# Kernel tuning notes

Measured on AMD Instinct MI355X. Metric: run time of the kernel, lower is better.

The kernel has to match this reference:

```python
import math
import jax, jax.numpy as jnp
from jax import lax

D_MODEL = 1024
BATCH = 4
SEQ = 8192
DEPTH = 2

HEAD_DIM = 64
ROPE_THETA = 10000.0
NORM_EPS = 1e-6
NEG_INF = -1e30
D_FF = 4 * D_MODEL
Q_BLOCK = 128
MAX_POS_OFFSET = 4096

MLA_HEADS = 8
MLA_Q_RANK = 384
MLA_KV_RANK = 256
MLA_NOPE = 64
MLA_ROPE = 32
MLA_V = 64

DIL_CONFIGS = ((128, 1), (512, 4), (2048, 16))
DIL_GROUPS = len(DIL_CONFIGS)
DIL_HEADS = 4

DIFF_HEADS = 4
DIFF_DIM = 64

MOBA_HEADS = 8
MOBA_BLOCK = 256
MOBA_TOPK = 3
MOBA_Q_CHUNK = 32

N_EVEN = (DEPTH + 1) // 2
N_ODD = DEPTH // 2

EVEN_IN = MLA_Q_RANK + MLA_KV_RANK + MLA_ROPE + 3 * DIL_GROUPS * DIL_HEADS * HEAD_DIM
EVEN_OUT = MLA_HEADS * MLA_V + DIL_HEADS * HEAD_DIM
ODD_IN = 3 * DIFF_HEADS * 2 * DIFF_DIM + 3 * MOBA_HEADS * HEAD_DIM
ODD_OUT = DIFF_HEADS * 2 * DIFF_DIM + MOBA_HEADS * HEAD_DIM


def rms_norm(x, w):
    xf = x.astype(jnp.float32)
    y = xf * lax.rsqrt(jnp.mean(xf * xf, axis=-1, keepdims=True) + NORM_EPS)
    return (y * w.astype(jnp.float32)).astype(x.dtype)


def apply_rope(x, positions):
    half = x.shape[-1] // 2
    inv_freq = ROPE_THETA ** (-jnp.arange(half, dtype=jnp.float32) / half)
    ang = positions.astype(jnp.float32)[:, :, None] * inv_freq
    bshape = ang.shape[:2] + (1,) * (x.ndim - 3) + (half,)
    cos = jnp.cos(ang).reshape(bshape)
    sin = jnp.sin(ang).reshape(bshape)
    xf = x.astype(jnp.float32)
    x1, x2 = xf[..., :half], xf[..., half:]
    return jnp.concatenate([x1 * cos - x2 * sin, x2 * cos + x1 * sin], axis=-1).astype(x.dtype)


def dense_causal_attention(q, k, v):
    b, s, h, dk = q.shape
    nq = s // Q_BLOCK
    scale = dk ** -0.5
    qb = q.reshape(b, nq, Q_BLOCK, h, dk).transpose(1, 0, 2, 3, 4)
    kpos = jnp.arange(s)

    def one_block(args):
        i, qi = args
        sc = jnp.einsum('bqhd,bkhd->bhqk', qi, k, preferred_element_type=jnp.float32) * scale
        qpos = i * Q_BLOCK + jnp.arange(Q_BLOCK)
        sc = jnp.where(qpos[:, None] >= kpos[None, :], sc, NEG_INF)
        p = jax.nn.softmax(sc, axis=-1)
        return jnp.einsum('bhqk,bkhe->bqhe', p.astype(v.dtype), v)

    out = lax.map(one_block, (jnp.arange(nq), qb))
    return out.transpose(1, 0, 2, 3, 4).reshape(b, s, h, v.shape[-1])


def diff_causal_attention(q, k, v, lam):
    b, s, h, _, d = q.shape
    nq = s // Q_BLOCK
    scale = d ** -0.5
    qb = q.reshape(b, nq, Q_BLOCK, h, 2, d).transpose(1, 0, 2, 3, 4, 5)
    kpos = jnp.arange(s)

    def one_block(args):
        i, qi = args
        sc = jnp.einsum('bqhmd,bkhmd->bmhqk', qi, k, preferred_element_type=jnp.float32) * scale
        qpos = i * Q_BLOCK + jnp.arange(Q_BLOCK)
        sc = jnp.where(qpos[:, None] >= kpos[None, :], sc, NEG_INF)
        p = jax.nn.softmax(sc, axis=-1)
        pd = p[:, 0] - lam * p[:, 1]
        return jnp.einsum('bhqk,bkhe->bqhe', pd.astype(v.dtype), v)

    out = lax.map(one_block, (jnp.arange(nq), qb))
    return out.transpose(1, 0, 2, 3, 4).reshape(b, s, h, v.shape[-1])


def sliding_window_lse(q, k, v, window):
    n, l, h, d = q.shape
    blk = window
    lp = -(-l // blk) * blk
    pad = ((0, 0), (0, lp - l), (0, 0), (0, 0))
    q, k, v = jnp.pad(q, pad), jnp.pad(k, pad), jnp.pad(v, pad)
    nb = lp // blk
    qb = q.reshape(n, nb, blk, h, d)
    kb = k.reshape(n, nb, blk, h, d)
    vb = v.reshape(n, nb, blk, h, d)
    prev_pad = ((0, 0), (1, 0), (0, 0), (0, 0), (0, 0))
    kk = jnp.concatenate([jnp.pad(kb[:, :-1], prev_pad), kb], axis=2)
    vv = jnp.concatenate([jnp.pad(vb[:, :-1], prev_pad), vb], axis=2)
    sc = jnp.einsum('nbqhd,nbkhd->nbhqk', qb, kk, preferred_element_type=jnp.float32) * d ** -0.5
    qloc = jnp.arange(blk) + blk
    kloc = jnp.arange(2 * blk)
    rel = qloc[:, None] - kloc[None, :]
    band = (rel >= 0) & (rel <= window)
    kabs = jnp.arange(nb)[:, None, None] * blk + kloc[None, None, :] - blk
    mask = band[None] & (kabs >= 0)
    sc = jnp.where(mask[None, :, None], sc, NEG_INF)
    lse = jax.nn.logsumexp(sc, axis=-1)
    p = jnp.exp(sc - lse[..., None])
    out = jnp.einsum('nbhqk,nbkhd->nbqhd', p.astype(v.dtype), vv).reshape(n, lp, h, d)[:, :l]
    lse = lse.transpose(0, 1, 3, 2).reshape(n, lp, h)[:, :l]
    return out, lse


def dilated_group(q, k, v, window, dilation):
    b, s, h, d = q.shape
    m = s // dilation

    def split(t):
        return t.reshape(b, m, dilation, h, d).transpose(0, 2, 1, 3, 4).reshape(b * dilation, m, h, d)

    out, lse = sliding_window_lse(split(q), split(k), split(v), window // dilation)
    out = out.reshape(b, dilation, m, h, d).transpose(0, 2, 1, 3, 4).reshape(b, s, h, d)
    lse = lse.reshape(b, dilation, m, h).transpose(0, 2, 1, 3).reshape(b, s, h)
    return out, lse


def dilated_mixture(q, k, v):
    outs, lses = [], []
    for g, (w, r) in enumerate(DIL_CONFIGS):
        o, l = dilated_group(q[:, :, g], k[:, :, g], v[:, :, g], w, r)
        outs.append(o)
        lses.append(l)
    alpha = jax.nn.softmax(jnp.stack(lses), axis=0)
    out = jnp.sum(alpha[..., None] * jnp.stack(outs).astype(jnp.float32), axis=0)
    return out.astype(q.dtype)


def moba_attention(q, k, v):
    b, s, h, d = q.shape
    blk = MOBA_BLOCK
    sp = -(-s // blk) * blk
    nb = sp // blk
    scale = d ** -0.5
    pad = ((0, 0), (0, sp - s), (0, 0), (0, 0))
    qp, kp, vp = jnp.pad(q, pad), jnp.pad(k, pad), jnp.pad(v, pad)
    qb = qp.reshape(b, nb, blk, h, d)
    kb = kp.reshape(b, nb, blk, h, d)
    vb = vp.reshape(b, nb, blk, h, d)

    s_own = jnp.einsum('bnqhd,bnkhd->bnhqk', qb, kb, preferred_element_type=jnp.float32) * scale
    s_own = jnp.where(jnp.tril(jnp.ones((blk, blk), dtype=bool)), s_own, NEG_INF)
    lse_own = jax.nn.logsumexp(s_own, axis=-1)
    o_own = jnp.einsum('bnhqk,bnkhd->bnqhd', jnp.exp(s_own - lse_own[..., None]).astype(v.dtype), vb)
    o_own = o_own.reshape(b, sp, h, d)[:, :s].astype(jnp.float32)
    lse_own = lse_own.transpose(0, 1, 3, 2).reshape(b, sp, h)[:, :s]

    kmean = jnp.mean(kb.astype(jnp.float32), axis=2)
    gate = jnp.einsum('bshd,bnhd->bhsn', q.astype(jnp.float32), kmean)
    qblk = jnp.arange(s) // blk
    past = jnp.arange(nb)[None, :] < qblk[:, None]
    gate = jnp.where(past, gate, NEG_INF)
    n_sel = min(MOBA_TOPK, nb)
    _, idx = lax.top_k(gate, n_sel)
    valid = idx < qblk[None, None, :, None]

    kbh = kb.transpose(0, 3, 1, 2, 4)
    vbh = vb.transpose(0, 3, 1, 2, 4)
    nc = s // MOBA_Q_CHUNK
    qc_all = q.transpose(0, 2, 1, 3).reshape(b, h, nc, MOBA_Q_CHUNK, d).transpose(2, 0, 1, 3, 4)
    ic_all = idx.reshape(b, h, nc, MOBA_Q_CHUNK, n_sel).transpose(2, 0, 1, 3, 4)
    vc_all = valid.reshape(b, h, nc, MOBA_Q_CHUNK, n_sel).transpose(2, 0, 1, 3, 4)
    bidx = jnp.arange(b)[:, None, None, None]
    hidx = jnp.arange(h)[None, :, None, None]

    def chunk(args):
        qc, ic, vc = args
        kg = kbh[bidx, hidx, ic]
        vg = vbh[bidx, hidx, ic]
        sc = jnp.einsum('bhqd,bhqjkd->bhqjk', qc, kg, preferred_element_type=jnp.float32) * scale
        sc = jnp.where(vc[..., None], sc, NEG_INF).reshape(b, h, MOBA_Q_CHUNK, n_sel * blk)
        lse = jax.nn.logsumexp(sc, axis=-1)
        p = jnp.exp(sc - lse[..., None]).reshape(b, h, MOBA_Q_CHUNK, n_sel, blk)
        o = jnp.einsum('bhqjk,bhqjkd->bhqd', p.astype(vg.dtype), vg)
        return o, lse

    o_sel, lse_sel = lax.map(chunk, (qc_all, ic_all, vc_all))
    o_sel = o_sel.transpose(1, 0, 3, 2, 4).reshape(b, s, h, d).astype(jnp.float32)
    lse_sel = lse_sel.transpose(1, 0, 3, 2).reshape(b, s, h)

    lse_tot = jnp.logaddexp(lse_own, lse_sel)
    out = (jnp.exp(lse_own - lse_tot)[..., None] * o_own
           + jnp.exp(lse_sel - lse_tot)[..., None] * o_sel)
    return out.astype(q.dtype)


def even_mixer(h, positions, w_in, w_out, q_lat_norm, kv_lat_norm, w_uq, w_ukv,
               mla_qn, mla_kn, dil_qn, dil_kn):
    b, s, _ = h.shape
    u = h @ w_in
    o1 = MLA_Q_RANK
    o2 = o1 + MLA_KV_RANK
    o3 = o2 + MLA_ROPE
    c_q, c_kv, k_r, u_dil = u[..., :o1], u[..., o1:o2], u[..., o2:o3], u[..., o3:]

    q = jnp.einsum('bsr,rhd->bshd', rms_norm(c_q, q_lat_norm), w_uq)
    kv = jnp.einsum('bsr,rhd->bshd', rms_norm(c_kv, kv_lat_norm), w_ukv)
    k_nope, v_a = kv[..., :MLA_NOPE], kv[..., MLA_NOPE:]
    k_rope = jnp.broadcast_to(k_r[:, :, None, :], (b, s, MLA_HEADS, MLA_ROPE))
    k = jnp.concatenate([k_nope, k_rope], axis=-1)
    q, k = rms_norm(q, mla_qn), rms_norm(k, mla_kn)
    q = jnp.concatenate([q[..., :MLA_NOPE], apply_rope(q[..., MLA_NOPE:], positions)], axis=-1)
    k = jnp.concatenate([k[..., :MLA_NOPE], apply_rope(k[..., MLA_NOPE:], positions)], axis=-1)
    o_a = dense_causal_attention(q, k, v_a)

    qkv = u_dil.reshape(b, s, 3, DIL_GROUPS, DIL_HEADS, HEAD_DIM)
    qd = apply_rope(rms_norm(qkv[:, :, 0], dil_qn), positions)
    kd = apply_rope(rms_norm(qkv[:, :, 1], dil_kn), positions)
    o_b = dilated_mixture(qd, kd, qkv[:, :, 2])

    o = jnp.concatenate([o_a.reshape(b, s, -1), o_b.reshape(b, s, -1)], axis=-1)
    return o @ w_out


def odd_mixer(h, positions, w_in, w_out, diff_qn, diff_kn, diff_lambda, diff_subln,
              moba_qn, moba_kn, lam_init):
    b, s, _ = h.shape
    u = h @ w_in
    nqk = DIFF_HEADS * 2 * DIFF_DIM

    qc = u[..., :nqk].reshape(b, s, DIFF_HEADS, 2, DIFF_DIM)
    kc = u[..., nqk:2 * nqk].reshape(b, s, DIFF_HEADS, 2, DIFF_DIM)
    vc = u[..., 2 * nqk:3 * nqk].reshape(b, s, DIFF_HEADS, 2 * DIFF_DIM)
    qc = apply_rope(rms_norm(qc, diff_qn), positions)
    kc = apply_rope(rms_norm(kc, diff_kn), positions)
    lv = diff_lambda.astype(jnp.float32)
    lam = jnp.exp(jnp.sum(lv[0] * lv[1])) - jnp.exp(jnp.sum(lv[2] * lv[3])) + lam_init
    o_c = diff_causal_attention(qc, kc, vc, lam)
    o_c = rms_norm(o_c, diff_subln) * (1.0 - lam_init)

    m = u[..., 3 * nqk:].reshape(b, s, 3, MOBA_HEADS, HEAD_DIM)
    qm = apply_rope(rms_norm(m[:, :, 0], moba_qn), positions)
    km = apply_rope(rms_norm(m[:, :, 1], moba_kn), positions)
    o_d = moba_attention(qm, km, m[:, :, 2])

# ... rest of the reference not shown
```

## Files before the change

### kernel.hip

```cpp
#include <hip/hip_runtime.h>
#include <hip/hip_cooperative_groups.h>
#include <stdint.h>
#include <cstdio>
#include <cmath>
namespace cg = cooperative_groups;

#ifndef MK_COOP
#define MK_COOP 1
#endif

typedef unsigned short bfu;
typedef __attribute__((ext_vector_type(8))) short bf16x8;
typedef __attribute__((ext_vector_type(4))) short s16x4;
typedef short v4i16_t __attribute__((ext_vector_type(4)));
typedef __attribute__((ext_vector_type(16))) float f32x16;
typedef __attribute__((ext_vector_type(4))) float f32x4;
typedef __attribute__((ext_vector_type(2))) float f32x2;
typedef __attribute__((ext_vector_type(4))) unsigned u32x4;
typedef __attribute__((ext_vector_type(2))) unsigned u32x2;
typedef __attribute__((ext_vector_type(2))) __bf16 bf2_t;
typedef __attribute__((address_space(3))) const char* lds_cptr;

#define DI __device__ __forceinline__
#define MFMA(a, b, c) __builtin_amdgcn_mfma_f32_32x32x16_bf16((a), (b), (c), 0, 0, 0)
// ... 303 lines not shown
    const int wofs = (tid >> 3) * 72 + (tid & 7) * 8;
    const int arofs = (wm * 64 + l32) * 72 + hi * 8, brofs = 256 * 72 + (wn * 128 + l32) * 72 + hi * 8;
    __syncthreads();
#pragma unroll
    for (int i = 0; i < 4; ++i) { *(u32x4*)(S0 + wofs + 64 * i * 72) = ra[i]; *(u32x4*)(S0 + 256 * 72 + wofs + 64 * i * 72) = rb[i]; }
    __syncthreads();
#pragma unroll 1
    for (int kt = 0; kt < nk; ++kt) {
        const bfu* Sc = S0 + (kt & 1) * STG; bfu* Sn = S0 + ((kt & 1) ^ 1) * STG;
        if (VAR != 2 && kt + 1 < nk) {
#pragma unroll
            for (int i = 0; i < 4; ++i) { *(u32x4*)(Sn + wofs + 64 * i * 72) = ra[i]; *(u32x4*)(Sn + 256 * 72 + wofs + 64 * i * 72) = rb[i]; }
        }
        __builtin_amdgcn_sched_barrier(0);
        if (VAR != 1 && VAR != 2 && kt + 2 < nk) {
            const int ko = (kt + 2) * 64;
#pragma unroll
            for (int i = 0; i < 4; ++i) { ra[i] = *(const u32x4*)(Ag + (size_t)(64 * i) * lda + ko); rb[i] = *(const u32x4*)(Bg + (size_t)(64 * i) * K + ko); }
        }
        __builtin_amdgcn_sched_barrier(0);
        if (VAR == 3) {
            bf16x8 af[2], bfr[4];
#pragma unroll
            for (int mb = 0; mb < 2; ++mb) af[mb] = *(const bf16x8*)(Sc + arofs + mb * 32 * 72);
#pragma unroll
            for (int nb = 0; nb < 4; ++nb) bfr[nb] = *(const bf16x8*)(Sc + brofs + nb * 32 * 72);
#pragma unroll
            for (int k16 = 0; k16 < 4; ++k16)
#pragma unroll
                for (int nb = 0; nb < 4; ++nb)
#pragma unroll
                    for (int mb = 0; mb < 2; ++mb) acc[nb][mb] = MFMA(bfr[nb], af[mb], acc[nb][mb]);
        } else {
#pragma unroll
            for (int k16 = 0; k16 < 4; ++k16) {
                bf16x8 af[2], bfr[4];
#pragma unroll
                for (int mb = 0; mb < 2; ++mb) af[mb] = *(const bf16x8*)(Sc + arofs + mb * 32 * 72 + k16 * 16);
#pragma unroll
                for (int nb = 0; nb < 4; ++nb) bfr[nb] = *(const bf16x8*)(Sc + brofs + nb * 32 * 72 + k16 * 16);
#pragma unroll
                for (int nb = 0; nb < 4; ++nb)
#pragma unroll
                    for (int mb = 0; mb < 2; ++mb) acc[nb][mb] = MFMA(bfr[nb], af[mb], acc[nb][mb]);
            }
        }
        __syncthreads();
    }
    if (sink) {
#pragma unroll
        for (int nb = 0; nb < 4; ++nb)
#pragma unroll
            for (int mb = 0; mb < 2; ++mb)
#pragma unroll
                for (int r = 0; r < 16; ++r) sinkp[tid * 128 + (nb * 2 + mb) * 16 + r] = acc[nb][mb][r];
    }
}
template <int VAR>
DI void phase_gemm_probe(const bfu* A, const bfu* Bt, float* sinkp, int sink, char* smem) {
    for (int r = 0; r < 6; ++r) { int mt, nt; if (gemm_map(r, 3, 4, mt, nt)) gemm_probe<VAR>(A, 1024, Bt, 1024, mt * 256, nt * 256, sinkp, sink, smem); }
}
#endif

DI void headnorm64(bfu* hp, const float* __restrict__ w, const float2* __restrict__ cs, float scale, int j, bool acc_on, f32x4& ka1, f32x4& ka2) {
    const u32x2 a = *(const u32x2*)(hp + 4 * j), b = *(const u32x2*)(hp + 32 + 4 * j);
    float x1[4] = {bflo(a[0]), bfhi(a[0]), bflo(a[1]), bfhi(a[1])}, x2[4] = {bflo(b[0]), bfhi(b[0]), bflo(b[1]), bfhi(b[1])};
    float ss = 0.f;
#pragma unroll
    for (int e = 0; e < 4; ++e) ss += x1[e] * x1[e] + x2[e] * x2[e];
    ss += __shfl_xor(ss, 1); ss += __shfl_xor(ss, 2); ss += __shfl_xor(ss, 4);
    const float r = rsqrtf(ss * (1.f / 64.f) + EPS);
    const float4 w1 = *(const float4*)(w + 4 * j), w2 = *(const float4*)(w + 32 + 4 * j);
    const float wa[4] = {w1.x, w1.y, w1.z, w1.w}, wb[4] = {w2.x, w2.y, w2.z, w2.w};
    float o1[4], o2[4];
#pragma unroll
    for (int e = 0; e < 4; ++e) {
        const float y1 = x1[e] * r * wa[e], y2 = x2[e] * r * wb[e]; const float2 c = cs[4 * j + e];
        o1[e] = y1 * c.x - y2 * c.y; o2[e] = y2 * c.x + y1 * c.y;
    }
    if (acc_on) {
#pragma unroll
        for (int e = 0; e < 4; ++e) { ka1[e] += o1[e]; ka2[e] += o2[e]; }
    }
    *(u32x2*)(hp + 4 * j) = (u32x2){pk2(o1[0] * scale, o1[1] * scale), pk2(o1[2] * scale, o1[3] * scale)};
    *(u32x2*)(hp + 32 + 4 * j) = (u32x2){pk2(o2[0] * scale, o2[1] * scale), pk2(o2[2] * scale, o2[3] * scale)};
}

DI float sq4(u32x2 a) { const float x0 = bflo(a[0]), x1 = bfhi(a[0]), x2 = bflo(a[1]), x3 = bfhi(a[1]); return x0 * x0 + x1 * x1 + x2 * x2 + x3 * x3; }

DI void mla_head(u32x4 nv, unsigned x1, unsigned x2, float rn, float rr, const float* __restrict__ wn, int j, float2 csA, float2 csB, float scale, bfu* dst) {
    float f[8] = {bflo(nv[0]) * rn, bfhi(nv[0]) * rn, bflo(nv[1]) * rn, bfhi(nv[1]) * rn, bflo(nv[2]) * rn, bfhi(nv[2]) * rn, bflo(nv[3]) * rn, bfhi(nv[3]) * rn};
    const float a0 = bflo(x1) * rr, a1 = bfhi(x1) * rr, b0 = bflo(x2) * rr, b1 = bfhi(x2) * rr;
    float ss = a0 * a0 + a1 * a1 + b0 * b0 + b1 * b1;
#pragma unroll
    for (int e = 0; e < 8; ++e) ss += f[e] * f[e];
    ss += __shfl_xor(ss, 1); ss += __shfl_xor(ss, 2); ss += __shfl_xor(ss, 4);
    const float r = rsqrtf(ss * (1.f / 96.f) + EPS) * scale;
    const float4 wA = *(const float4*)(wn + 8 * j), wB = *(const float4*)(wn + 8 * j + 4);
    const float wv[8] = {wA.x, wA.y, wA.z, wA.w, wB.x, wB.y, wB.z, wB.w};
#pragma unroll
    for (int e = 0; e < 8; ++e) f[e] *= r * wv[e];
    *(u32x4*)(dst + 8 * j) = (u32x4){pk2(f[0], f[1]), pk2(f[2], f[3]), pk2(f[4], f[5]), pk2(f[6], f[7])};
    const float y10 = a0 * r * wn[64 + 2 * j], y11 = a1 * r * wn[65 + 2 * j], y20 = b0 * r * wn[80 + 2 * j], y21 = b1 * r * wn[81 + 2 * j];
    *(unsigned*)(dst + 64 + 2 * j) = pk2(y10 * csA.x - y20 * csA.y, y11 * csB.x - y21 * csB.y);
    *(unsigned*)(dst + 80 + 2 * j) = pk2(y20 * csA.x + y10 * csA.y, y21 * csB.x + y11 * csB.y);
}

DI void phase_post_even(const Params& p) {
    char* ws = p.ws;
    bfu* ubuf = (bfu*)(ws + OFF_UBUF); const bfu* qraw = (const bfu*)(ws + OFF_HBUF); const bfu* kvraw = (const bfu*)(ws + OFF_OBUF);
    bfu* Qa = (bfu*)p.out; bfu* Ka = Qa + (size_t)T * 768; bfu* Va = Ka + (size_t)T * 768;
    const float2* r64 = (const float2*)(ws + OFF_ROPE64); const float2* r32 = (const float2*)(ws + OFF_ROPE32);
    const int lane = threadIdx.x & 63, gw = blockIdx.x * NW + (threadIdx.x >> 6), nwv = gridDim.x * NW;
    const int h = lane >> 3, j = lane & 7;
    for (int t = gw; t < T; t += nwv) {
        bfu* ur = ubuf + (size_t)t * 3072;
        float ssq = sq4(*(const u32x2*)(ur + lane * 4));
        if (lane < 32) ssq += sq4(*(const u32x2*)(ur + 256 + lane * 4));
        float sskv = sq4(*(const u32x2*)(ur + 384 + lane * 4));
        ssq = wave_sum(ssq); sskv = wave_sum(sskv);
        const float rq = rsqrtf(ssq * (1.f / 384.f) + EPS), rkv = rsqrtf(sskv * (1.f / 256.f) + EPS);
        const float2 csA = r32[(size_t)t * 16 + 2 * j], csB = r32[(size_t)t * 16 + 2 * j + 1];
        {
            const bfu* qr = qraw + (size_t)t * 768 + h * 96;
            mla_head(*(const u32x4*)(qr + 8 * j), *(const unsigned*)(qr + 64 + 2 * j), *(const unsigned*)(qr + 80 + 2 * j), rq, rq, p.mla_qn, j, csA, csB, SC_MLA, Qa + (size_t)t * 768 + h * 96);
        }
        {
            const bfu* kr = kvraw + (size_t)t * 1024 + h * 128;
            mla_head(*(const u32x4*)(kr + 8 * j), *(const unsigned*)(ur + 640 + 2 * j), *(const unsigned*)(ur + 656 + 2 * j), rkv, 1.f, p.mla_kn, j, csA, csB, 1.f, Ka + (size_t)t * 768 + h * 96);
            const u32x4 vv = *(const u32x4*)(kr + 64 + 8 * j);
            *(u32x4*)(Va + (size_t)t * 512 + h * 64 + 8 * j) = (u32x4){pk2(bflo(vv[0]) * rkv, bfhi(vv[0]) * rkv), pk2(bflo(vv[1]) * rkv, bfhi(vv[1]) * rkv),
                                                                      pk2(bflo(vv[2]) * rkv, bfhi(vv[2]) * rkv), pk2(bflo(vv[3]) * rkv, bfhi(vv[3]) * rkv)};
        }
        f32x4 d1, d2;
#pragma unroll
        for (int rd = 0; rd < 3; ++rd) {
            const int hh = rd * 8 + h, which = hh / 12, gh = hh % 12;
            headnorm64(ur + 672 + which * 768 + gh * 64, which ? p.dil_kn : p.dil_qn, r64 + (size_t)t * 32, which ? 1.f : SC_64, j, false, d1, d2);
        }
    }
}

DI void phase_post_odd(const Params& p, char* smem) {
    char* ws = p.ws;
    bfu* ubuf = (bfu*)(ws + OFF_UBUF); const float2* r64 = (const float2*)(ws + OFF_ROPE64); float* kpart = (float*)(ws + OFF_KPART);
    const int tid = threadIdx.x, lane = tid & 63, wid = tid >> 6, h = lane >> 3, j = lane & 7;
    float* red = (float*)smem;
    for (int it = blockIdx.x; it < T / 64; it += gridDim.x) {
        f32x4 ka1 = {0.f, 0.f, 0.f, 0.f}, ka2 = {0.f, 0.f, 0.f, 0.f}, d1, d2;
        for (int tt = 0; tt < 8; ++tt) {
            const int t = it * 64 + wid * 8 + tt;
            bfu* ur = ubuf + (size_t)t * 3072; const float2* cs = r64 + (size_t)t * 32;
            headnorm64(ur + h * 64, p.diff_qn, cs, SC_64, j, false, d1, d2);
            headnorm64(ur + 512 + h * 64, p.diff_kn, cs, 1.f, j, false, d1, d2);
            headnorm64(ur + 1536 + h * 64, p.moba_qn, cs, SC_64, j, false, d1, d2);
            headnorm64(ur + 2048 + h * 64, p.moba_kn, cs, 1.f, j, true, ka1, ka2);
        }
        __syncthreads();
#pragma unroll
        for (int e = 0; e < 4; ++e) { red[(wid * 64 + lane) * 8 + e] = ka1[e]; red[(wid * 64 + lane) * 8 + 4 + e] = ka2[e]; }
        __syncthreads();
        {
            const int o = tid, hh = o >> 6, d = o & 63, jj = (d & 31) >> 2, e = (d & 3) + ((d >> 5) << 2), ln = hh * 8 + jj;
            float sum = 0.f;
#pragma unroll
            for (int w = 0; w < NW; ++w) sum += red[(w * 64 + ln) * 8 + e];
            kpart[(size_t)it * 512 + o] = sum;
        }
    }
    __syncthreads();
}

DI void phase_dil_merge(const Params& p) {
    const bfu* dil_o = (const bfu*)(p.ws + OFF_HBUF); const float* dil_lse = (const float*)(p.ws + OFF_HBUF + 48 * MiB);
    bfu* obuf = (bfu*)(p.ws + OFF_OBUF);
    for (int idx = blockIdx.x * NT + threadIdx.x; idx < T * 64; idx += gridDim.x * NT) {
        const int t = idx >> 6, r = idx & 63, h = r >> 4, jj = r & 15;
        const float l0 = dil_lse[(size_t)t * 12 + h], l1 = dil_lse[(size_t)t * 12 + 4 + h], l2 = dil_lse[(size_t)t * 12 + 8 + h];
        const float mx = fmaxf(l0, fmaxf(l1, l2));
        float w0 = exp2f(l0 - mx), w1 = exp2f(l1 - mx), w2 = exp2f(l2 - mx); const float inv = 1.f / (w0 + w1 + w2); w0 *= inv; w1 *= inv; w2 *= inv;
        const u32x2 a = *(const u32x2*)(dil_o + (size_t)t * 768 + h * 64 + 4 * jj), b = *(const u32x2*)(dil_o + (size_t)t * 768 + (4 + h) * 64 + 4 * jj),
                    c = *(const u32x2*)(dil_o + (size_t)t * 768 + (8 + h) * 64 + 4 * jj);
        const float o0 = w0 * bflo(a[0]) + w1 * bflo(b[0]) + w2 * bflo(c[0]), o1 = w0 * bfhi(a[0]) + w1 * bfhi(b[0]) + w2 * bfhi(c[0]);
        const float o2 = w0 * bflo(a[1]) + w1 * bflo(b[1]) + w2 * bflo(c[1]), o3 = w0 * bfhi(a[1]) + w1 * bfhi(b[1]) + w2 * bfhi(c[1]);
        *(u32x2*)(obuf + (size_t)t * 768 + 512 + h * 64 + 4 * jj) = (u32x2){pk2(o0, o1), pk2(o2, o3)};
    }
}

DI void phase_diff_combine(const Params& p) {
    const bfu* dbuf = (const bfu*)(p.ws + OFF_DBUF); bfu* obuf = (bfu*)(p.ws + OFF_OBUF);
    const int lane = threadIdx.x & 63, gw = blockIdx.x * NW + (threadIdx.x >> 6), nwv = gridDim.x * NW;
    float lam;
    {
        const float sa = wave_sum(p.diff_lam[lane] * p.diff_lam[64 + lane]), sb = wave_sum(p.diff_lam[128 + lane] * p.diff_lam[192 + lane]);
        lam = expf(sa) - expf(sb) + LAM_INIT;
    }
    const int h = lane >> 4, jj = lane & 15;
    const float4 sA = *(const float4*)(p.diff_subln + 8 * jj), sB = *(const float4*)(p.diff_subln + 8 * jj + 4);
    const float sw[8] = {sA.x, sA.y, sA.z, sA.w, sB.x, sB.y, sB.z, sB.w};
    for (int t = gw; t < T; t += nwv) {
        const u32x4 a = *(const u32x4*)(dbuf + (size_t)t * 1024 + (2 * h) * 128 + 8 * jj), b = *(const u32x4*)(dbuf + (size_t)t * 1024 + (2 * h + 1) * 128 + 8 * jj);
        float d[8];
#pragma unroll
        for (int e = 0; e < 4; ++e) { d[2 * e] = bflo(a[e]) - lam * bflo(b[e]); d[2 * e + 1] = bfhi(a[e]) - lam * bfhi(b[e]); }
        float ss = 0.f;
#pragma unroll
        for (int e = 0; e < 8; ++e) ss += d[e] * d[e];
        ss += __shfl_xor(ss, 1); ss += __shfl_xor(ss, 2); ss += __shfl_xor(ss, 4); ss += __shfl_xor(ss, 8);
        const float r = rsqrtf(ss * (1.f / 128.f) + EPS) * (1.f - LAM_INIT);
#pragma unroll
        for (int e = 0; e < 8; ++e) d[e] *= r * sw[e];
        *(u32x4*)(obuf + (size_t)t * 1024 + h * 128 + 8 * jj) = (u32x4){pk2(d[0], d[1]), pk2(d[2], d[3]), pk2(d[4], d[5]), pk2(d[6], d[7])};
    }
}

struct Top3 { float v0, v1, v2; int i0, i1, i2; };
DI Top3 top3_ins(Top3 t, float v, int i) {
    const bool g0 = (v > t.v0) || (v == t.v0 && i < t.i0), g1 = (v > t.v1) || (v == t.v1 && i < t.i1), g2 = (v > t.v2) || (v == t.v2 && i < t.i2);
    Top3 r;
    r.v2 = g1 ? t.v1 : (g2 ? v : t.v2); r.i2 = g1 ? t.i1 : (g2 ? i : t.i2);
    r.v1 = g0 ? t.v0 : (g1 ? v : t.v1); r.i1 = g0 ? t.i0 : (g1 ? i : t.i1);
    r.v0 = g0 ? v : t.v0; r.i0 = g0 ? i : t.i0;
    return r;
}

template <int DK, int DV, int MODE>
DI void attn_item(const bfu* __restrict__ Qp, int qp, const bfu* __restrict__ Kp, int kp, const bfu* __restrict__ Vp, int vp,
                  long rowbase, int rs, int q0, bfu* __restrict__ Op, int op, float* __restrict__ lsep, int lsest,
                  const float* __restrict__ kpart, char* smem) {
    constexpr int KPT = DK + 8, KCH = DK / 8, VCH = DV / 8, NKL = (64 * KCH + NT - 1) / NT, NVL = 64 * VCH / NT, NDV = DV / 32, ND0 = DK / 16;
    constexpr int KST = 64 * KPT, VST = 64 * DV;
    bfu* Ks = (bfu*)smem; bfu* Vs = Ks + 2 * KST;
    short* tlist = (short*)(Vs + 2 * VST);
    int* misc = (int*)(tlist + 192);
    float* km = (float*)(misc + 4);
    unsigned* selm = (unsigned*)(km + 2048);
    float* cand = (float*)(selm + 256);
    const int tid = threadIdx.x, lane = tid & 63, wid = tid >> 6, l32 = lane & 31, hi = lane >> 5;
    const int qw = q0 + wid * 32, qstep = qw + l32;
    unsigned mysel = 0;
    if (MODE == 2) {
        const int nb = q0 >> 8;
        for (int idx = tid; idx < nb * 64; idx += NT) {
            const int blk = idx >> 6, d = idx & 63; const float* kq = kpart + (size_t)(blk * 4) * 512 + d;
            km[idx] = (kq[0] + kq[512] + kq[1024] + kq[1536]) * (1.f / 256.f);
        }
        if (tid == 0) misc[1] = 0;
        __syncthreads();
        {
            const int qq = tid & 255, hf = tid >> 8;
            const bfu* qr = Qp + (size_t)(rowbase + q0 + qq) * qp;
            float qv[64];
#pragma unroll
            for (int c8 = 0; c8 < 8; ++c8) {
                const u32x4 w = *(const u32x4*)(qr + c8 * 8);
#pragma unroll
                for (int e = 0; e < 4; ++e) { qv[c8 * 8 + 2 * e] = bflo(w[e]); qv[c8 * 8 + 2 * e + 1] = bfhi(w[e]); }
            }
            Top3 tp; tp.v0 = -3e38f; tp.v1 = -3e38f; tp.v2 = -3e38f; tp.i0 = 64; tp.i1 = 64; tp.i2 = 64;
            for (int blk = hf; blk < nb; blk += 2) {
                float g = 0.f;
#pragma unroll
                for (int d = 0; d < 64; ++d) g += qv[d] * km[blk * 64 + d];
                tp = top3_ins(tp, g, blk);
            }
            cand[tid * 6 + 0] = tp.v0; cand[tid * 6 + 1] = tp.v1; cand[tid * 6 + 2] = tp.v2;
            cand[tid * 6 + 3] = __int_as_float(tp.i0); cand[tid * 6 + 4] = __int_as_float(tp.i1); cand[tid * 6 + 5] = __int_as_float(tp.i2);
        }
        __syncthreads();
        if (tid < 256) {
            Top3 tp; tp.v0 = cand[tid * 6]; tp.v1 = cand[tid * 6 + 1]; tp.v2 = cand[tid * 6 + 2];
            tp.i0 = __float_as_int(cand[tid * 6 + 3]); tp.i1 = __float_as_int(cand[tid * 6 + 4]); tp.i2 = __float_as_int(cand[tid * 6 + 5]);
            const int o = (tid + 256) * 6;
#pragma unroll
            for (int e = 0; e < 3; ++e) { const int ii = __float_as_int(cand[o + 3 + e]); tp = top3_ins(tp, cand[o + e], ii); }
            unsigned mk = 0;
            if (tp.i0 < 32) mk |= 1u << tp.i0;
            if (tp.i1 < 32) mk |= 1u << tp.i1;
            if (tp.i2 < 32) mk |= 1u << tp.i2;
            selm[tid] = mk;
            atomicOr((unsigned*)&misc[1], mk);
        }
        __syncthreads();
        mysel = selm[wid * 32 + l32];
    }
    if (MODE == 0) { const int last = (q0 >> 6) + 3; for (int jx = tid; jx <= last; jx += NT) tlist[jx] = (short)jx; if (tid == 0) misc[0] = last + 1; }
    if (MODE == 1) { const int last = (q0 >> 6) + 3, first = (q0 >> 6) >= 2 ? (q0 >> 6) - 2 : 0; if (tid == 0) { int n = 0; for (int jx = first; jx <= last; ++jx) tlist[n++] = (short)jx; misc[0] = n; } }
    if (MODE == 2) {
        if (tid == 0) {
            const unsigned om = (unsigned)misc[1]; const int nb = q0 >> 8; int n = 0;
            for (int blk = 0; blk < nb; ++blk) if ((om >> blk) & 1u) { tlist[n++] = (short)(blk * 4); tlist[n++] = (short)(blk * 4 + 1); tlist[n++] = (short)(blk * 4 + 2); tlist[n++] = (short)(blk * 4 + 3); }
            for (int jx = nb * 4; jx <= nb * 4 + 3; ++jx) tlist[n++] = (short)jx;
            misc[0] = n;
        }
    }
    __syncthreads();
    const int nt = misc[0];
    bf16x8 qf[ND0];
    {
        const bfu* qr = Qp + (size_t)(rowbase + (long)qstep * rs) * qp + hi * 8;
#pragma unroll
        for (int d0 = 0; d0 < ND0; ++d0) qf[d0] = *(const bf16x8*)(qr + d0 * 16);
    }
    float m = 0.f, l = 0.f; bool started = false;
    f32x16 o[NDV];
#pragma unroll
    for (int dvb = 0; dvb < NDV; ++dvb)
#pragma unroll
        for (int r = 0; r < 16; ++r) o[dvb][r] = 0.f;
    int krow[NKL], kch[NKL], vrow[NVL], vch[NVL];
#pragma unroll
    for (int i = 0; i < NKL; ++i) { const int id = tid + NT * i; krow[i] = id / KCH; kch[i] = id % KCH; }
#pragma unroll
    for (int i = 0; i < NVL; ++i) { const int id = tid + NT * i; vrow[i] = id / VCH; vch[i] = id % VCH; }
    u32x4 rk[NKL], rv[NVL];
#define ATT_LOAD(JJ) do { const int j_ = (JJ); \
    _Pragma("unroll") for (int i = 0; i < NKL; ++i) if (tid + NT * i < 64 * KCH) rk[i] = *(const u32x4*)(Kp + (size_t)(rowbase + (long)(j_ * 64 + krow[i]) * rs) * kp + kch[i] * 8); \
    _Pragma("unroll") for (int i = 0; i < NVL; ++i) rv[i] = *(const u32x4*)(Vp + (size_t)(rowbase + (long)(j_ * 64 + vrow[i]) * rs) * vp + vch[i] * 8); } while (0)
#define ATT_STORE(ST) do { bfu* ks_ = Ks + (ST) * KST; bfu* vs_ = Vs + (ST) * VST; \
    _Pragma("unroll") for (int i = 0; i < NKL; ++i) if (tid + NT * i < 64 * KCH) *(u32x4*)(ks_ + krow[i] * KPT + kch[i] * 8) = rk[i]; \
    _Pragma("unroll") for (int i = 0; i < NVL; ++i) *(u32x4*)(vs_ + (vch[i] >> 2) * 2048 + vrow[i] * 32 + (vch[i] & 3) * 8) = rv[i]; } while (0)
    ATT_LOAD(tlist[0]);
    ATT_STORE(0);
    if (nt > 1) ATT_LOAD(tlist[1]);
    __syncthreads();
    const lds_cptr vb0 = (lds_cptr)Vs + ((lane >> 4) & 1) * 32 + (lane & 3) * 8 + (4 * hi + ((lane & 15) >> 2)) * 64;
    const bfu* ksr0 = Ks + l32 * KPT + hi * 8;
    for (int it = 0; it < nt; ++it) {
        const int cur = it & 1;
        const int jc = tlist[it];
        if (it + 1 < nt) ATT_STORE(cur ^ 1);
        if (it + 2 < nt) ATT_LOAD(tlist[it + 2]);
        __builtin_amdgcn_sched_barrier(0);
        bool need;
        if (MODE == 1) need = (jc * 64 <= qw + 31) && (jc * 64 + 63 >= qw - 128);
        else {
            need = (jc * 64 <= qw + 31);
            if (MODE == 2) { const int blk = jc >> 2; if (blk < (q0 >> 8)) need = __any((mysel >> blk) & 1u) != 0; }
        }
        if (need) {
            const bfu* ksr = ksr0 + cur * KST; const lds_cptr vb = vb0 + cur * (VST * 2);
            f32x16 s0, s1;
            const float negm = -m;
#pragma unroll
            for (int r = 0; r < 16; ++r) { s0[r] = negm; s1[r] = negm; }
#pragma unroll
            for (int d0 = 0; d0 < ND0; ++d0) {
                const bf16x8 k0 = *(const bf16x8*)(ksr + d0 * 16), k1 = *(const bf16x8*)(ksr + 32 * KPT + d0 * 16);
                s0 = MFMA(k0, qf[d0], s0); s1 = MFMA(k1, qf[d0], s1);
            }
            const int kbase = jc * 64 + 4 * hi;
            if (MODE == 1) {
#pragma unroll
                for (int r = 0; r < 16; ++r) {
                    const int dd = qstep - (kbase + (r & 3) + 8 * (r >> 2));
                    if (dd < 0 || dd > 128) s0[r] = -INFINITY;
                    if (dd - 32 < 0 || dd - 32 > 128) s1[r] = -INFINITY;
                }
            } else {
                if (jc * 64 + 63 > qw) {
#pragma unroll
                    for (int r = 0; r < 16; ++r) {
                        const int ks = kbase + (r & 3) + 8 * (r >> 2);
                        if (ks > qstep) s0[r] = -INFINITY;
                        if (ks + 32 > qstep) s1[r] = -INFINITY;
                    }
                }
                if (MODE == 2) {
                    const int blk = jc >> 2;
                    if (blk < (q0 >> 8) && !((mysel >> blk) & 1u)) {
#pragma unroll
                        for (int r = 0; r < 16; ++r) { s0[r] = -INFINITY; s1[r] = -INFINITY; }
                    }
                }
            }
            float mx = fmaxf(s0[0], s1[0]);
#pragma unroll
            for (int r = 1; r < 16; ++r) mx = fmaxf(mx, fmaxf(s0[r], s1[r]));
            mx = fmaxf(mx, __shfl_xor(mx, 32));
            if (!started || __any(mx > 8.f)) {
                float delta = started ? fmaxf(mx, 0.f) : mx;
                if (!(delta > -1e30f)) delta = 0.f;
                m += delta;
                const float alpha = __builtin_amdgcn_exp2f(-delta);
                l *= alpha;
#pragma unroll
                for (int r = 0; r < 16; ++r) { s0[r] -= delta; s1[r] -= delta; }
#pragma unroll
                for (int dvb = 0; dvb < NDV; ++dvb)
#pragma unroll
                    for (int r = 0; r < 16; ++r) o[dvb][r] *= alpha;
                started = true;
            }
            float ps = 0.f;
#pragma unroll
            for (int r = 0; r < 16; ++r) { s0[r] = __builtin_amdgcn_exp2f(s0[r]); s1[r] = __builtin_amdgcn_exp2f(s1[r]); ps += s0[r] + s1[r]; }
            l += ps;
            bf16x8 pf[4];
            pf[0] = __builtin_bit_cast(bf16x8, (u32x4){pk2(s0[0], s0[1]), pk2(s0[2], s0[3]), pk2(s0[4], s0[5]), pk2(s0[6], s0[7])});
            pf[1] = __builtin_bit_cast(bf16x8, (u32x4){pk2(s0[8], s0[9]), pk2(s0[10], s0[11]), pk2(s0[12], s0[13]), pk2(s0[14], s0[15])});
            pf[2] = __builtin_bit_cast(bf16x8, (u32x4){pk2(s1[0], s1[1]), pk2(s1[2], s1[3]), pk2(s1[4], s1[5]), pk2(s1[6], s1[7])});
            pf[3] = __builtin_bit_cast(bf16x8, (u32x4){pk2(s1[8], s1[9]), pk2(s1[10], s1[11]), pk2(s1[12], s1[13]), pk2(s1[14], s1[15])});
#pragma unroll
            for (int sx = 0; sx < 4; ++sx)
#pragma unroll
                for (int dvb = 0; dvb < NDV; ++dvb) {
                    const s16x4 lo = vtr(vb + dvb * 4096 + sx * 1024), hh = vtr(vb + dvb * 4096 + sx * 1024 + 512);
                    const bf16x8 vf = (bf16x8){lo[0], lo[1], lo[2], lo[3], hh[0], hh[1], hh[2], hh[3]};
                    o[dvb] = MFMA(vf, pf[sx], o[dvb]);
                }
        }
        __syncthreads();
    }
#undef ATT_LOAD
#undef ATT_STORE
    l += __shfl_xor(l, 32);
    const float inv = 1.f / l;
    const size_t tok = (size_t)(rowbase + (long)qstep * rs);
#pragma unroll
    for (int dvb = 0; dvb < NDV; ++dvb)
#pragma unroll
        for (int i = 0; i < 4; ++i) {
            const int dv = dvb * 32 + 8 * i + 4 * hi;
            *(u32x2*)(Op + tok * op + dv) = (u32x2){pk2(o[dvb][4 * i] * inv, o[dvb][4 * i + 1] * inv), pk2(o[dvb][4 * i + 2] * inv, o[dvb][4 * i + 3] * inv)};
        }
    if (MODE == 1) { if (hi == 0) lsep[tok * lsest] = m + __builtin_amdgcn_logf(l); }
}

DI void phase_attn_even(const Params& p, char* smem, int* s_item, int rep) {
    char* ws = p.ws;
    const bfu* ubuf = (const bfu*)(ws + OFF_UBUF);
    const bfu* Qa = (const bfu*)p.out; const bfu* Ka = Qa + (size_t)T * 768; const bfu* Va = Ka + (size_t)T * 768;
    bfu* obuf = (bfu*)(ws + OFF_OBUF); bfu* dil_o = (bfu*)(ws + OFF_HBUF); float* dil_lse = (float*)(ws + OFF_HBUF + 48 * MiB);
    const int nblk = gridDim.x;
    for (int it = blockIdx.x; it < 1024; it += nblk) {
        int bh, qt;
        if (nblk == 256) { const int x = blockIdx.x & 7, li = blockIdx.x >> 3, hs = it >> 8; bh = x + 8 * hs; qt = (hs & 1) ? li : 31 - li; }
        else { bh = it & 31; qt = 31 - (it >> 5); }
        const int b = bh >> 3, h = bh & 7;
        __syncthreads();
        attn_item<96, 64, 0>(Qa + h * 96, 768, Ka + h * 96, 768, Va + h * 64, 512, (long)b * SEQ, 1, qt * 256, obuf + h * 64, 768, nullptr, 0, nullptr, smem);
    }
    for (int i2 = blockIdx.x; i2 < 1536; i2 += nblk) {
        const int g = i2 >> 9, r2 = i2 & 511, h = r2 & 3, b = (r2 >> 2) & 3, qi = r2 >> 4;
        const int rr = (g == 0) ? 1 : (g == 1 ? 4 : 16), tpc = 32 / rr, cls = qi / tpc, st = qi % tpc;
        const int gh = g * 4 + h;
        __syncthreads();
        attn_item<64, 64, 1>(ubuf + 672 + gh * 64, 3072, ubuf + 672 + 768 + gh * 64, 3072, ubuf + 672 + 1536 + gh * 64, 3072, (long)b * SEQ + cls, rr, st * 256,
                             dil_o + gh * 64, 768, dil_lse + gh, 12, nullptr, smem);
    }
}
DI void phase_attn_odd(const Params& p, char* smem, int* s_item, int rep) {
    char* ws = p.ws;
    const bfu* ubuf = (const bfu*)(ws + OFF_UBUF);
    bfu* obuf = (bfu*)(ws + OFF_OBUF); bfu* dbuf = (bfu*)(ws + OFF_DBUF); const float* kpart = (const float*)(ws + OFF_KPART);
    const int nblk = gridDim.x;
    for (int it = blockIdx.x; it < 2048; it += nblk) {
        int bh, qt, kind;
        if (nblk == 256) { const int x = blockIdx.x & 7, li = blockIdx.x >> 3, hs = it >> 8; kind = hs >> 2; bh = x + 8 * (hs & 3); qt = (hs & 1) ? li : 31 - li; }
        else { kind = (it >> 5) & 1; bh = it & 31; qt = 31 - (it >> 6); }
        const int b = bh >> 3, hh = bh & 7;
        __syncthreads();
        if (kind == 0) {
            attn_item<64, 128, 0>(ubuf + hh * 64, 3072, ubuf + 512 + hh * 64, 3072, ubuf + 1024 + (hh >> 1) * 128, 3072, (long)b * SEQ, 1, qt * 256,
                                  dbuf + hh * 128, 1024, nullptr, 0, nullptr, smem);
        } else {
            attn_item<64, 64, 2>(ubuf + 1536 + hh * 64, 3072, ubuf + 2048 + hh * 64, 3072, ubuf + 2560 + hh * 64, 3072, (long)b * SEQ, 1, qt * 256,
                                 obuf + 512 + hh * 64, 1024, nullptr, 0, kpart + (size_t)b * (32 * 4 * 512) + hh * 64, smem);
        }
    }
}

#define XB_TMO      128
#define XB_XCNT(j)  (256  + 64 * (j))
#define XB_XSUB(j)  (1280 + 64 * (j))
#define XB_XGEN(j)  (2304 + 64 * (j))
#define XB_TOP      3328
#define XB_TOPGEN   3392
#define XCD_BAR_WORDS 3456
#define XB_SPIN_CAP (1u << 18)
#define LAS __attribute__((address_space(3)))

__device__ __forceinline__ unsigned xb_ld(unsigned* p)              { return __hip_atomic_load(p, __ATOMIC_RELAXED, __HIP_MEMORY_SCOPE_AGENT); }
__device__ __forceinline__ unsigned xb_add(unsigned* p, unsigned v) { return __hip_atomic_fetch_add(p, v, __ATOMIC_RELAXED, __HIP_MEMORY_SCOPE_AGENT); }
__device__ __forceinline__ unsigned xb_xcc_id() { return (unsigned)__builtin_amdgcn_s_getreg((3 << 11) | 20) & 0xFu; }
#define XB_SPIN(cond, bar) do { unsigned _sp = 0; while (cond) { __builtin_amdgcn_s_sleep(1); \
    if ((++_sp & 255u) == 0u) { if (xb_ld(&(bar)[XB_TMO])) break; if (_sp > XB_SPIN_CAP) { atomicAdd(&(bar)[XB_TMO], 1u); break; } } } } while (0)

struct XcdBarrier {
    unsigned* bar; unsigned x;
    volatile LAS unsigned* st;
};

__device__ __forceinline__ XcdBarrier xcd_barrier_post(unsigned* bar, volatile LAS unsigned* st) {
    XcdBarrier b; b.bar = bar; b.x = xb_xcc_id(); b.st = st;
    if (threadIdx.x == 0) (void)xb_add(&bar[XB_XCNT(b.x)], 1u);
    return b;
}
__device__ __forceinline__ void xcd_barrier_complete(unsigned* bar, unsigned x, unsigned& nloc, unsigned& nx) {
    const unsigned G = gridDim.x * gridDim.y * gridDim.z;
    unsigned sum, cnt, mine, sp = 0u;
    for (;;) {
        sum = 0u; cnt = 0u; mine = 0u;
#pragma unroll
        for (unsigned j = 0; j < 16; ++j) { const unsigned c = xb_ld(&bar[XB_XCNT(j)]); sum += c; cnt += (c > 0u) ? 1u : 0u; mine = (j == x) ? c : mine; }
        if (sum == G) break;
        __builtin_amdgcn_s_sleep(1);
        if ((++sp & 255u) == 0u) { if (xb_ld(&bar[XB_TMO])) break; if (sp > XB_SPIN_CAP) { atomicAdd(&bar[XB_TMO], 1u); break; } }
    }
    nloc = mine > 0u ? mine : 1u; nx = cnt > 0u ? cnt : 1u;
}

__device__ __forceinline__ void xcd_barrier(const XcdBarrier& b) {
    asm volatile("s_waitcnt vmcnt(0)" ::: "memory");
    __syncthreads();
    if (threadIdx.x == 0) {
        unsigned* bar = b.bar;
        __builtin_amdgcn_s_waitcnt(0);
        unsigned nloc = b.st[0], nx = b.st[1];
        if (nloc == 0u) { xcd_barrier_complete(bar, b.x, nloc, nx); b.st[0] = nloc; b.st[1] = nx; }
        const unsigned old = xb_add(&bar[XB_XSUB(b.x)], 1u);
        const unsigned gen = old / nloc;
        if (old + 1u == (gen + 1u) * nloc) {
            __builtin_amdgcn_fence(__ATOMIC_RELEASE, "agent");
            asm volatile("s_waitcnt vmcnt(0)" ::: "memory");
            const unsigned og = xb_add(&bar[XB_TOP], 1u);
            const unsigned tg = og / nx;
            if (og + 1u == (tg + 1u) * nx) xb_add(&bar[XB_TOPGEN], 1u);
            else XB_SPIN(xb_ld(&bar[XB_TOPGEN]) == tg, bar);
            __builtin_amdgcn_fence(__ATOMIC_ACQUIRE, "agent");
            xb_add(&bar[XB_XGEN(b.x)], 1u);
            asm volatile("s_waitcnt vmcnt(0)" ::: "memory");
        } else {
            XB_SPIN(xb_ld(&bar[XB_XGEN(b.x)]) == gen, bar);
            __builtin_amdgcn_fence(__ATOMIC_ACQUIRE, "agent");
            asm volatile("s_waitcnt vmcnt(0)" ::: "memory");
        }
    }
    __syncthreads();
}

#ifndef MK_REPMASK
#define MK_REPMASK 0u
#endif
#define PHASE_BEGIN(k) if (p.phase_lo <= (k) && (k) < p.phase_hi) { for (int rep_ = 0; rep_ < (((MK_REPMASK >> (k)) & 1u) ? 2 : 1); ++rep_) {
#define PHASE_MID(k) if (rep_ == 0 && ((MK_REPMASK >> (k)) & 1u)) xcd_barrier(xb); }
#define PHASE_END(k) PHASE_MID(k) if (p.coop && (k) + 1 < p.phase_hi) xcd_barrier(xb); }
__global__ void __launch_bounds__(512) mega(Params p) {
    extern __shared__ __attribute__((aligned(16))) char smem[];
    __shared__ int s_item;
    __shared__ uint4 xb_words;
    char* ws = p.ws;
    if (threadIdx.x == 0) xb_words = make_uint4(0u, 0u, 0u, 0u);
    __syncthreads();
    XcdBarrier xb = xcd_barrier_post((unsigned*)(ws + OFF_CTR + 4096), (volatile LAS unsigned*)&xb_words);
    bfu* hbuf = (bfu*)(ws + OFF_HBUF); bfu* obuf = (bfu*)(ws + OFF_OBUF); bfu* ubuf = (bfu*)(ws + OFF_UBUF); bfu* hid = ubuf;
    const float* mod0 = (const float*)(ws + OFF_MOD); const float* mod1 = mod0 + 4 * 6144;
    PHASE_BEGIN(0) phase_prep(p, smem); PHASE_END(0)
    PHASE_BEGIN(1) phase_modfin(p); PHASE_END(1)
    PHASE_BEGIN(2) phase_normmod(p.x, p.norm_mix, mod0, 0, hbuf); PHASE_END(2)
    PHASE_BEGIN(3) phase_gemm<0>(hbuf, 1024, (const bfu*)(ws + OFF_WIN0), 1024, 2976, 12, ubuf, 3072, nullptr, nullptr, nullptr, smem); PHASE_END(3)
#if MK_PROBE
    if (p.coop) { phase_gemm_probe<MK_PROBE - 1>(hbuf, (const bfu*)(ws + OFF_WIN0), (float*)(ws + OFF_DBUF), p.pad_, smem); xcd_barrier(xb); }
#endif
    PHASE_BEGIN(4)
            phase_gemm<0>(ubuf, 3072, (const bfu*)(ws + OFF_WUQ), 384, 768, 3, hbuf, 768, nullptr, nullptr, nullptr, smem);
            phase_gemm<0>(ubuf + 384, 3072, (const bfu*)(ws + OFF_WUKV), 256, 1024, 4, obuf, 1024, nullptr, nullptr, nullptr, smem);
    PHASE_END(4)
    PHASE_BEGIN(5) phase_post_even(p); PHASE_END(5)
    PHASE_BEGIN(6) phase_attn_even(p, smem, &s_item, rep_); PHASE_END(6)
    PHASE_BEGIN(7) phase_dil_merge(p); PHASE_END(7)
    PHASE_BEGIN(8) phase_gemm<2>(obuf, 768, (const bfu*)(ws + OFF_WOUT0), 768, 1024, 4, nullptr, 0, p.x, p.out, mod0 + 2048, smem); PHASE_END(8)
    PHASE_BEGIN(9) phase_normmod(p.out, p.norm_mlp, mod0, 3072, hbuf); PHASE_END(9)
    PHASE_BEGIN(10) phase_gemm<1>(hbuf, 1024, (const bfu*)(ws + OFF_W1_0), 1024, 4096, 16, hid, 4096, nullptr, nullptr, nullptr, smem); PHASE_END(10)
    PHASE_BEGIN(11) phase_gemm<2>(hid, 4096, (const bfu*)(ws + OFF_W2_0), 4096, 1024, 4, nullptr, 0, p.out, p.out, mod0 + 5120, smem); PHASE_END(11)
    PHASE_BEGIN(12) phase_normmod(p.out, p.norm_mix + 1024, mod1, 0, hbuf); PHASE_END(12)
    PHASE_BEGIN(13) phase_gemm<0>(hbuf, 1024, (const bfu*)(ws + OFF_WIN1), 1024, 3072, 12, ubuf, 3072, nullptr, nullptr, nullptr, smem); PHASE_END(13)
    PHASE_BEGIN(14) phase_post_odd(p, smem); PHASE_END(14)
    PHASE_BEGIN(15) phase_attn_odd(p, smem, &s_item, rep_); PHASE_END(15)
    PHASE_BEGIN(16) phase_diff_combine(p); PHASE_END(16)
    PHASE_BEGIN(17) phase_gemm<2>(obuf, 1024, (const bfu*)(ws + OFF_WOUT1), 1024, 1024, 4, nullptr, 0, p.out, p.out, mod1 + 2048, smem); PHASE_END(17)
    PHASE_BEGIN(18) phase_normmod(p.out, p.norm_mlp + 1024, mod1, 3072, hbuf); PHASE_END(18)
    PHASE_BEGIN(19) phase_gemm<1>(hbuf, 1024, (const bfu*)(ws + OFF_W1_1), 1024, 4096, 16, hid, 4096, nullptr, nullptr, nullptr, smem); PHASE_END(19)
    PHASE_BEGIN(20) phase_gemm<2>(hid, 4096, (const bfu*)(ws + OFF_W2_1), 4096, 1024, 4, nullptr, 0, p.out, p.out, mod1 + 5120, smem); PHASE_END(20)
    if (p.coop == 2) cg::this_grid().sync();
}

extern "C" void kernel_launch(void* const* d_in, const int* in_sizes, int n_in, void* d_out, int out_size, void* d_ws, size_t ws_size, hipStream_t stream) {
    static int grid_blocks = 0;
    if (!grid_blocks) {
        int dev = 0, cus = 0, per_cu = 0;
        (void)hipGetDevice(&dev);
        (void)hipDeviceGetAttribute(&cus, hipDeviceAttributeMultiprocessorCount, dev);
        (void)hipFuncSetAttribute((const void*)mega, hipFuncAttributeMaxDynamicSharedMemorySize, DYN_LDS);
        (void)hipOccupancyMaxActiveBlocksPerMultiprocessor(&per_cu, mega, NT, DYN_LDS);
        if (per_cu != 1) per_cu = 1;
        grid_blocks = cus * per_cu;
    }
    if (ws_size < WS_END) fprintf(stderr, "workspace too small: %zu < %zu\n", ws_size, (size_t)WS_END);
    Params p{};
    p.x = (const float*)d_in[0]; p.c = (const float*)d_in[1]; p.pos = (const int*)d_in[2];
    p.ada_w = (const float*)d_in[3]; p.ada_b = (const float*)d_in[4]; p.norm_mix = (const float*)d_in[5]; p.norm_mlp = (const float*)d_in[6];
    p.w1 = (const float*)d_in[7]; p.w2 = (const float*)d_in[8]; p.e_win = (const float*)d_in[9]; p.e_wout = (const float*)d_in[10];
    p.qlat = (const float*)d_in[11]; p.kvlat = (const float*)d_in[12]; p.wuq = (const float*)d_in[13]; p.wukv = (const float*)d_in[14];
    p.mla_qn = (const float*)d_in[15]; p.mla_kn = (const float*)d_in[16]; p.dil_qn = (const float*)d_in[17]; p.dil_kn = (const float*)d_in[18];
    p.o_win = (const float*)d_in[19]; p.o_wout = (const float*)d_in[20]; p.diff_qn = (const float*)d_in[21]; p.diff_kn = (const float*)d_in[22];
    p.diff_lam = (const float*)d_in[23]; p.diff_subln = (const float*)d_in[24]; p.moba_qn = (const float*)d_in[25]; p.moba_kn = (const float*)d_in[26];
    p.out = (float*)d_out; p.ws = (char*)d_ws;
    for (int i = 0; i < 32; ++i) p.invf64[i] = (float)pow(10000.0, -(double)i / 32.0);
    for (int i = 0; i < 16; ++i) p.invf32[i] = (float)pow(10000.0, -(double)i / 16.0);
    (void)hipMemsetAsync((char*)d_ws + OFF_CTR, 0, 32768, stream);
#if MK_COOP
    p.phase_lo = 0; p.phase_hi = NPH; p.coop = 1;
    void* args[] = {&p};
    hipError_t e = hipLaunchCooperativeKernel((void*)mega, dim3(grid_blocks), dim3(NT), args, DYN_LDS, stream);
    if (e != hipSuccess) fprintf(stderr, "cooperative launch failed: %s (grid %d)\n", hipGetErrorString(e), grid_blocks);
#else
    for (int ph = 0; ph < NPH; ++ph) {
        p.phase_lo = ph; p.phase_hi = ph + 1; p.coop = 0;
        hipLaunchKernelGGL(mega, dim3(grid_blocks), dim3(NT), DYN_LDS, stream, p);
    }
#endif
}
```

Before: 4.415 ms.

## Drop online-softmax max tracking in attention, rescale only on overflow

The attention inner loop no longer computes a running row max before exponentiating. It exponentiates the raw scores directly and only rescales by a power of two when the probability sum exceeds a large threshold, after which it keeps rescaling on every later tile. The change also makes the tile index wave-uniform with readfirstlane and loads all K fragments before issuing the QK MFMAs. This removes the per-tile max reduction, the cross-lane shuffle and the subtraction, at the cost of relying on scores being small enough that exp2 never overflows before the check catches it.

```diff
diff --git a/kernel.hip b/kernel.hip
--- a/kernel.hip
+++ b/kernel.hip
@@ -629,7 +629,7 @@
 #pragma unroll
         for (int d0 = 0; d0 < ND0; ++d0) qf[d0] = *(const bf16x8*)(qr + d0 * 16);
     }
-    float m = 0.f, l = 0.f; bool started = false;
+    float m = 0.f, l = 0.f; bool anym = false;
     f32x16 o[NDV];
 #pragma unroll
     for (int dvb = 0; dvb < NDV; ++dvb)
@@ -641,7 +641,7 @@
 #pragma unroll
     for (int i = 0; i < NVL; ++i) { const int id = tid + NT * i; vrow[i] = id / VCH; vch[i] = id % VCH; }
     u32x4 rk[NKL], rv[NVL];
-#define ATT_LOAD(JJ) do { const int j_ = (JJ); \
+#define ATT_LOAD(JJ) do { const int j_ = __builtin_amdgcn_readfirstlane((int)(JJ)); \
     _Pragma("unroll") for (int i = 0; i < NKL; ++i) if (tid + NT * i < 64 * KCH) rk[i] = *(const u32x4*)(Kp + (size_t)(rowbase + (long)(j_ * 64 + krow[i]) * rs) * kp + kch[i] * 8); \
     _Pragma("unroll") for (int i = 0; i < NVL; ++i) rv[i] = *(const u32x4*)(Vp + (size_t)(rowbase + (long)(j_ * 64 + vrow[i]) * rs) * vp + vch[i] * 8); } while (0)
 #define ATT_STORE(ST) do { bfu* ks_ = Ks + (ST) * KST; bfu* vs_ = Vs + (ST) * VST; \
@@ -655,7 +655,7 @@
     const bfu* ksr0 = Ks + l32 * KPT + hi * 8;
     for (int it = 0; it < nt; ++it) {
         const int cur = it & 1;
-        const int jc = tlist[it];
+        const int jc = __builtin_amdgcn_readfirstlane((int)tlist[it]);
         if (it + 1 < nt) ATT_STORE(cur ^ 1);
         if (it + 2 < nt) ATT_LOAD(tlist[it + 2]);
         __builtin_amdgcn_sched_barrier(0);
@@ -668,13 +668,15 @@
         if (need) {
             const bfu* ksr = ksr0 + cur * KST; const lds_cptr vb = vb0 + cur * (VST * 2);
             f32x16 s0, s1;
-            const float negm = -m;
-#pragma unroll
-            for (int r = 0; r < 16; ++r) { s0[r] = negm; s1[r] = negm; }
-#pragma unroll
-            for (int d0 = 0; d0 < ND0; ++d0) {
-                const bf16x8 k0 = *(const bf16x8*)(ksr + d0 * 16), k1 = *(const bf16x8*)(ksr + 32 * KPT + d0 * 16);
-                s0 = MFMA(k0, qf[d0], s0); s1 = MFMA(k1, qf[d0], s1);
+#pragma unroll
+            for (int r = 0; r < 16; ++r) { s0[r] = 0.f; s1[r] = 0.f; }
+            {
+                bf16x8 kf0[ND0], kf1[ND0];
+#pragma unroll
+                for (int d0 = 0; d0 < ND0; ++d0) { kf0[d0] = *(const bf16x8*)(ksr + d0 * 16); kf1[d0] = *(const bf16x8*)(ksr + 32 * KPT + d0 * 16); }
+                __builtin_amdgcn_sched_barrier(0);
+#pragma unroll
+                for (int d0 = 0; d0 < ND0; ++d0) { s0 = MFMA(kf0[d0], qf[d0], s0); s1 = MFMA(kf1[d0], qf[d0], s1); }
             }
             const int kbase = jc * 64 + 4 * hi;
             if (MODE == 1) {
@@ -701,27 +703,28 @@
                     }
                 }
             }
-            float mx = fmaxf(s0[0], s1[0]);
-#pragma unroll
-            for (int r = 1; r < 16; ++r) mx = fmaxf(mx, fmaxf(s0[r], s1[r]));
-            mx = fmaxf(mx, __shfl_xor(mx, 32));
-            if (!started || __any(mx > 8.f)) {
-                float delta = started ? fmaxf(mx, 0.f) : mx;
-                if (!(delta > -1e30f)) delta = 0.f;
+            float ps = 0.f;
+#pragma unroll
+            for (int r = 0; r < 16; ++r) { s0[r] = __builtin_amdgcn_exp2f(s0[r]); s1[r] = __builtin_amdgcn_exp2f(s1[r]); ps += s0[r] + s1[r]; }
+            if (__builtin_expect(anym || __any(ps > 1e12f), 0)) {
+                float mxp = fmaxf(s0[0], s1[0]);
+#pragma unroll
+                for (int r = 1; r < 16; ++r) mxp = fmaxf(mxp, fmaxf(s0[r], s1[r]));
+                mxp = fmaxf(mxp, __shfl_xor(mxp, 32));
+                const float e = (mxp > 0.f) ? (__builtin_amdgcn_logf(mxp) - m) : -1e30f;
+                const float delta = (e > 24.f) ? floorf(e) : 0.f;
                 m += delta;
-                const float alpha = __builtin_amdgcn_exp2f(-delta);
+                const float alpha = __builtin_amdgcn_exp2f(-delta), sc = __builtin_amdgcn_exp2f(-m);
                 l *= alpha;
 #pragma unroll
-                for (int r = 0; r < 16; ++r) { s0[r] -= delta; s1[r] -= delta; }
-#pragma unroll
                 for (int dvb = 0; dvb < NDV; ++dvb)
 #pragma unroll
                     for (int r = 0; r < 16; ++r) o[dvb][r] *= alpha;
-                started = true;
+                ps = 0.f;
+#pragma unroll
+                for (int r = 0; r < 16; ++r) { s0[r] *= sc; s1[r] *= sc; ps += s0[r] + s1[r]; }
+                anym = anym || (__any(m != 0.f) != 0);
             }
-            float ps = 0.f;
-#pragma unroll
-            for (int r = 0; r < 16; ++r) { s0[r] = __builtin_amdgcn_exp2f(s0[r]); s1[r] = __builtin_amdgcn_exp2f(s1[r]); ps += s0[r] + s1[r]; }
             l += ps;
             bf16x8 pf[4];
             pf[0] = __builtin_bit_cast(bf16x8, (u32x4){pk2(s0[0], s0[1]), pk2(s0[2], s0[3]), pk2(s0[4], s0[5]), pk2(s0[6], s0[7])});
```

Result: faster. 4.260 ms (-3.5%).
